# Kernel tuning notes

Measured on AMD Instinct MI355X. Metric: run time of the kernel, lower is better.

## Reference

```python
import jax
import jax.numpy as jnp
from jax import lax
import numpy as np

D_MODEL = 1024
BATCH = 16
SEQ = 256
DEPTH = 2
DEC_BATCH = 2
DEC_SEQ = 4096
PAST_LEN = 512

GRID_W = 64
Q_BLOCK = 128
ROPE_THETA = 10000.0
EPS = 1e-6

GQA_HEADS = 8
GQA_KV_HEADS = 2
GQA_REP = GQA_HEADS // GQA_KV_HEADS
GQA_HEAD_DIM = 64
GQA_WIDTH = GQA_HEADS * GQA_HEAD_DIM
GQA_KV_WIDTH = GQA_KV_HEADS * GQA_HEAD_DIM
GLA_HEADS = 4
GLA_DK = 64
GLA_DV = 128
GLA_WIDTH = GLA_HEADS * GLA_DV
GLA_K_WIDTH = GLA_HEADS * GLA_DK
GLA_RANK = 16
GLA_NORMALIZER = 16.0
GLA_CHUNK = 64
MLA_HEADS = 4
MLA_Q_LORA = 256
MLA_KV_LORA = 256
MLA_NOPE_DIM = 64
MLA_ROPE_DIM = 32
MLA_V_DIM = 128
MLA_WIDTH = MLA_HEADS * MLA_V_DIM

IN_SPLITS = (GQA_WIDTH, GQA_KV_WIDTH, GQA_KV_WIDTH, GQA_WIDTH,
             GLA_K_WIDTH, GLA_K_WIDTH, GLA_WIDTH, GLA_WIDTH, GLA_RANK, GLA_RANK,
             MLA_Q_LORA, MLA_KV_LORA, MLA_ROPE_DIM, MLA_WIDTH,
             D_MODEL, D_MODEL, D_MODEL)
N_IN = sum(IN_SPLITS)


def rms_norm(x, g):
    xf = x.astype(jnp.float32)
    y = xf * lax.rsqrt(jnp.mean(xf * xf, axis=-1, keepdims=True) + EPS)
    return (y * g.astype(jnp.float32)).astype(x.dtype)


def rope_1d(x, pos):
    half = x.shape[-1] // 2
    freqs = ROPE_THETA ** (-jnp.arange(half, dtype=jnp.float32) / half)
    ang = pos[:, None] * freqs
    ang = ang.reshape((1, ang.shape[0]) + (1,) * (x.ndim - 3) + (half,))
    cos, sin = jnp.cos(ang), jnp.sin(ang)
    xf = x.astype(jnp.float32)
    x1, x2 = xf[..., :half], xf[..., half:]
    return jnp.concatenate([x1 * cos - x2 * sin, x1 * sin + x2 * cos], axis=-1).astype(x.dtype)


def axial_rope(x, row, col):
    h = x.shape[-1] // 2
    return jnp.concatenate([rope_1d(x[..., :h], row), rope_1d(x[..., h:], col)], axis=-1)


def block_attention(q, k, v):
    b, nq, g, r, dq = q.shape
    dv = v.shape[-1]
    scale = dq ** -0.5
    qb = q.reshape(b, nq // Q_BLOCK, Q_BLOCK, g, r, dq).swapaxes(0, 1)

    def one_block(qi):
        s = jnp.einsum('bqgrd,bkgd->bgrqk', qi, k).astype(jnp.float32) * scale
        p = jax.nn.softmax(s, axis=-1).astype(v.dtype)
        return jnp.einsum('bgrqk,bkgv->bqgrv', p, v)

    o = lax.map(one_block, qb)
    return o.swapaxes(0, 1).reshape(b, nq, g * r, dv)


def gla_chunked(q, k, v, log_a, s0):
    b, n, h, dk = q.shape
    dv = v.shape[-1]
    nc = n // GLA_CHUNK

    def chunks(t):
        return t.astype(jnp.float32).reshape((b, nc, GLA_CHUNK) + t.shape[2:]).swapaxes(0, 1)

    mask = jnp.tril(jnp.ones((GLA_CHUNK, GLA_CHUNK), dtype=bool))[None, :, :, None, None]

    def step(s, inp):
        qc, kc, vc, gc = inp
        cum = jnp.cumsum(gc, axis=1)
        last = cum[:, -1]
        o_inter = jnp.einsum('bchk,bhkv->bchv', qc * jnp.exp(cum), s)
        decay = jnp.exp(jnp.where(mask, cum[:, :, None] - cum[:, None, :], -jnp.inf))
        att = jnp.einsum('bihk,bjhk,bijhk->bhij', qc, kc, decay)
        o_intra = jnp.einsum('bhij,bjhv->bihv', att, vc)
        s_new = jnp.exp(last)[..., None] * s + jnp.einsum(
            'bjhk,bjhv->bhkv', kc * jnp.exp(last[:, None] - cum), vc)
        return s_new, o_inter + o_intra

    s_fin, o = lax.scan(step, s0.astype(jnp.float32), (chunks(q), chunks(k), chunks(v), chunks(log_a)))
    return o.swapaxes(0, 1).reshape(b, n, h, dv), s_fin


def gla_bidirectional(q, k, v, la_f, la_b, s0_f, s0_b):
    flip = lambda t: jnp.flip(t, axis=1)
    o_f, s_f = gla_chunked(q, k, v, la_f, s0_f)
    o_b, s_b = gla_chunked(flip(q), flip(k), flip(v), flip(la_b), s0_b)
    return o_f + flip(o_b), s_f, s_b


def modulation(cond, w, b):
    m = (jax.nn.silu(cond) @ w + b)[..., None, :]
    return jnp.split(m, 3, axis=-1)


def mixer(h, p, pos, cache):
    bsz, n, _ = h.shape
    z = h @ p['w_in']
    offs = [int(i) for i in np.cumsum(IN_SPLITS)[:-1]]
    (qa, ka, va, ga, qg, kg, vg, gg, rf, rb,
     qlat, kvlat, kr, gc, m1, m2, m3) = jnp.split(z, offs, axis=-1)
    is_ctx = cache is None

    qa = rms_norm(qa.reshape(bsz, n, GQA_KV_HEADS, GQA_REP, GQA_HEAD_DIM), p['g_q_norm'])
    ka = rms_norm(ka.reshape(bsz, n, GQA_KV_HEADS, GQA_HEAD_DIM), p['g_k_norm'])
    va = va.reshape(bsz, n, GQA_KV_HEADS, GQA_HEAD_DIM)
    if is_ctx:
        k_all, v_all = ka, va
    else:
        row, col = pos
        qa = axial_rope(qa, row, col)
        k_all = jnp.concatenate([cache['gqa_k'].astype(h.dtype), axial_rope(ka, row, col)], axis=1)
        v_all = jnp.concatenate([cache['gqa_v'].astype(h.dtype), va], axis=1)
    y_a = block_attention(qa, k_all, v_all).reshape(bsz, n, GQA_WIDTH)
    y_a = (y_a * jax.nn.silu(ga)) @ p['w_o_gqa']

    qg = qg.reshape(bsz, n, GLA_HEADS, GLA_DK) * (GLA_DK ** -0.5)
    kg = kg.reshape(bsz, n, GLA_HEADS, GLA_DK)
    vg = vg.reshape(bsz, n, GLA_HEADS, GLA_DV)
    la_f = jax.nn.log_sigmoid((rf @ p['w_gla_decay_fwd'] + p['b_gla_decay_fwd']).astype(jnp.float32))
    la_b = jax.nn.log_sigmoid((rb @ p['w_gla_decay_bwd'] + p['b_gla_decay_bwd']).astype(jnp.float32))
    la_f = la_f.reshape(bsz, n, GLA_HEADS, GLA_DK) / GLA_NORMALIZER
    la_b = la_b.reshape(bsz, n, GLA_HEADS, GLA_DK) / GLA_NORMALIZER
    if is_ctx:
        s0_f = jnp.zeros((bsz, GLA_HEADS, GLA_DK, GLA_DV), jnp.float32)
        s0_b = s0_f
    else:
        s0_f, s0_b = cache['gla_fwd'], cache['gla_bwd']
    o_g, s_f, s_b = gla_bidirectional(qg, kg, vg, la_f, la_b, s0_f, s0_b)
    o_g = rms_norm(o_g.astype(h.dtype), p['g_gla_out']).reshape(bsz, n, GLA_WIDTH)
    y_b = (o_g * jax.nn.silu(gg)) @ p['w_o_gla']

    cq = (rms_norm(qlat, p['g_mla_q']) @ p['w_mla_uq']).reshape(bsz, n, MLA_HEADS, MLA_NOPE_DIM + MLA_ROPE_DIM)
    q_nope, q_rope = cq[..., :MLA_NOPE_DIM], cq[..., MLA_NOPE_DIM:]
    ckv = rms_norm(kvlat, p['g_mla_kv'])
    if is_ctx:
        ckv_all, kr_all = ckv, kr
    else:
        q_rope = axial_rope(q_rope, row, col)
        kr_lat = axial_rope(kr[:, :, None, :], row, col)[:, :, 0]
        ckv_all = jnp.concatenate([cache['mla_ckv'].astype(h.dtype), ckv], axis=1)
        kr_all = jnp.concatenate([cache['mla_krope'].astype(h.dtype), kr_lat], axis=1)
    nk = ckv_all.shape[1]
    kv = (ckv_all @ p['w_mla_ukv']).reshape(bsz, nk, MLA_HEADS, MLA_NOPE_DIM + MLA_V_DIM)
    k_nope, v_c = kv[..., :MLA_NOPE_DIM], kv[..., MLA_NOPE_DIM:]
    k_c = jnp.concatenate(
        [k_nope, jnp.broadcast_to(kr_all[:, :, None, :], (bsz, nk, MLA_HEADS, MLA_ROPE_DIM))], axis=-1)
    q_c = jnp.concatenate([q_nope, q_rope], axis=-1)[:, :, :, None, :]
    y_c = block_attention(q_c, k_c, v_c).reshape(bsz, n, MLA_WIDTH)
    y_c = (y_c * jax.nn.silu(gc)) @ p['w_o_mla']

    merged = jax.nn.sigmoid(m1) * y_a + jax.nn.sigmoid(m2) * y_b + jax.nn.sigmoid(m3) * y_c
    out = merged @ p['w_out']
    ctx_tensors = (ka, va, ckv, kr, s_f, s_b) if is_ctx else None
    return out, ctx_tensors


def setup_inputs(seed: int = 0) -> dict:
    key = jax.random.key(seed)
    keys = iter(jax.random.split(key, 40))
    L, D = DEPTH, D_MODEL

    def nrm(shape, scale):
        return jax.random.normal(next(keys), shape, jnp.float32) * scale

    return {
        'x_prompt': nrm((BATCH, SEQ, D), 1.0),
        'x_sample': nrm((DEC_BATCH, DEC_SEQ, D), 1.0),
        'cache_gqa_k': nrm((DEC_BATCH, DEPTH, PAST_LEN, GQA_KV_HEADS, GQA_HEAD_DIM), 1.0),
        'cache_gqa_v': nrm((DEC_BATCH, DEPTH, PAST_LEN, GQA_KV_HEADS, GQA_HEAD_DIM), 1.0),
        'cache_mla_ckv': nrm((DEC_BATCH, DEPTH, PAST_LEN, MLA_KV_LORA), 1.0),
        'cache_mla_krope': nrm((DEC_BATCH, DEPTH, PAST_LEN, MLA_ROPE_DIM), 1.0),
        'state_gla_fwd': nrm((DEC_BATCH, DEPTH, GLA_HEADS, GLA_DK, GLA_DV), 0.5),
        'state_gla_bwd': nrm((DEC_BATCH, DEPTH, GLA_HEADS, GLA_DK, GLA_DV), 0.5),
        'c': nrm((DEC_BATCH, D), 1.0),
        'c_ctx': nrm((D,), 1.0),
        'w_mod': nrm((L, D, 3 * D), 0.5 * D ** -0.5),
        'b_mod': nrm((L, 3 * D), 0.02),
        'g_pre': 1.0 + nrm((L, D), 0.02),
        'g_post': 1.0 + nrm((L, D), 0.02),
        'w_in': nrm((L, D, N_IN), D ** -0.5),
        'g_q_norm': 1.0 + nrm((L, GQA_HEAD_DIM), 0.02),
        'g_k_norm': 1.0 + nrm((L, GQA_HEAD_DIM), 0.02),
        'w_gla_decay_fwd': nrm((L, GLA_RANK, GLA_K_WIDTH), GLA_RANK ** -0.5),
        'b_gla_decay_fwd': nrm((L, GLA_K_WIDTH), 0.1),
        'w_gla_decay_bwd': nrm((L, GLA_RANK, GLA_K_WIDTH), GLA_RANK ** -0.5),
        'b_gla_decay_bwd': nrm((L, GLA_K_WIDTH), 0.1),
        'g_gla_out': 1.0 + nrm((L, GLA_DV), 0.02),
        'g_mla_q': 1.0 + nrm((L, MLA_Q_LORA), 0.02),
        'g_mla_kv': 1.0 + nrm((L, MLA_KV_LORA), 0.02),
        'w_mla_uq': nrm((L, MLA_Q_LORA, MLA_HEADS * (MLA_NOPE_DIM + MLA_ROPE_DIM)), MLA_Q_LORA ** -0.5),
        'w_mla_ukv': nrm((L, MLA_KV_LORA, MLA_HEADS * (MLA_NOPE_DIM + MLA_V_DIM)), MLA_KV_LORA ** -0.5),
        'w_o_gqa': nrm((L, GQA_WIDTH, D), GQA_WIDTH ** -0.5),
        'w_o_gla': nrm((L, GLA_WIDTH, D), GLA_WIDTH ** -0.5),
        'w_o_mla': nrm((L, MLA_WIDTH, D), MLA_WIDTH ** -0.5),
        'w_out': nrm((L, D, D), D ** -0.5),
    }

# ... rest of the reference not shown
```

## Files before the change

kernel.hip:

```cpp
#include <hip/hip_runtime.h>
#include <hip/hip_cooperative_groups.h>
#include <cstdio>
namespace cg = cooperative_groups;

typedef unsigned short bfr;
typedef __attribute__((ext_vector_type(8))) short bf16x8;
typedef __attribute__((ext_vector_type(4))) float f32x4;
typedef __attribute__((ext_vector_type(4))) unsigned u32x4;
typedef __attribute__((ext_vector_type(2))) unsigned u32x2;

#define NROWS 12288
#define NCTX 4096
#define ZLD 6976
#define LDT 72
#define SMEM_SHORTS (4 * 128 * LDT)

#define C_QA 0
#define C_KA 512
#define C_VA 640
#define C_GA 768
#define C_QG 1280
#define C_KG 1536
#define C_VG 1792
#define C_GG 2304
// ... 243 lines not shown
#pragma unroll
    for (int i = 0; i < QI; i++) glds16(qp[i] + T * 32, nb_ + 4096 + i * 2048 + tid * 8);
  };
  issue(0);
  issue(1);
  issue(2);
  const int pos = (g ^ (((l15 >> 3) & 1) * 3)) * 8;
  for (int kt = 0; kt < nk; kt++) {
    if (kt + 2 < nk) {
      if (QI == 2) asm volatile("s_waitcnt vmcnt(8)" ::: "memory"); else asm volatile("s_waitcnt vmcnt(6)" ::: "memory");
    } else if (kt + 1 < nk) {
      if (QI == 2) asm volatile("s_waitcnt vmcnt(4)" ::: "memory"); else asm volatile("s_waitcnt vmcnt(3)" ::: "memory");
    } else {
      asm volatile("s_waitcnt vmcnt(0)" ::: "memory");
    }
    __builtin_amdgcn_s_barrier();
    if (kt + 3 < nk) issue(kt + 3);
    const bfr* Ps = sm + (kt & 3) * STG;
    const bfr* Qs = Ps + 4096;
    bf16x8 pf[4], qf[NQ];
#pragma unroll
    for (int m = 0; m < 4; m++) pf[m] = *(const bf16x8*)(Ps + (wr * 64 + m * 16 + l15) * 32 + pos);
#pragma unroll
    for (int n = 0; n < NQ; n++) qf[n] = *(const bf16x8*)(Qs + (wc * 16 * NQ + n * 16 + l15) * 32 + pos);
#pragma unroll
    for (int m = 0; m < 4; m++)
#pragma unroll
      for (int n = 0; n < NQ; n++) acc[m][n] = mfma16(pf[m], qf[n], acc[m][n]);
  }
  __syncthreads();
}

__device__ __forceinline__ void gemm256x128(const bfr* __restrict__ P, long ldp, int pmax,
                                            const bfr* __restrict__ Q, long ldq, int K,
                                            f32x4 (&acc)[8][4], bfr* sm, int mode = 0) {
  const int tid = TIDX, lane = tid & 63, wid = tid >> 6;
  const int wr = wid >> 1, wc = wid & 1;
  const int l15 = lane & 15, g = lane >> 4;
  const bfr* pp[4];
  const bfr* qp[2];
  {
    const int r0 = tid >> 2;
    const int c = (tid & 3) ^ (((tid >> 5) & 1) * 3);
#pragma unroll
    for (int i = 0; i < 4; i++) pp[i] = P + (long)min(r0 + 64 * i, pmax - 1) * ldp + c * 8;
#pragma unroll
    for (int i = 0; i < 2; i++) qp[i] = Q + (long)(r0 + 64 * i) * ldq + c * 8;
  }
  const int nk = K >> 5;
#define GEMMW_ISSUE(T)                                                   \
  do {                                                                   \
    bfr* nb_ = sm + ((T) % 3) * 12288;                                   \
    glds16(pp[0] + (T) * 32, nb_ + tid * 8);                             \
    glds16(pp[1] + (T) * 32, nb_ + 2048 + tid * 8);                      \
    glds16(pp[2] + (T) * 32, nb_ + 4096 + tid * 8);                      \
    glds16(pp[3] + (T) * 32, nb_ + 6144 + tid * 8);                      \
    glds16(qp[0] + (T) * 32, nb_ + 8192 + tid * 8);                      \
    glds16(qp[1] + (T) * 32, nb_ + 10240 + tid * 8);                     \
  } while (0)
  GEMMW_ISSUE(0);
  GEMMW_ISSUE(1);
  const int pos = (g ^ (((l15 >> 3) & 1) * 3)) * 8;
  int st = 0;
  for (int kt = 0; kt < nk; kt++) {
    if (kt + 1 < nk) asm volatile("s_waitcnt vmcnt(6)" ::: "memory");
    else asm volatile("s_waitcnt vmcnt(0)" ::: "memory");
    __builtin_amdgcn_s_barrier();
    if (kt + 2 < nk && mode != 1) GEMMW_ISSUE(kt + 2);
    const bfr* Ps = sm + st * 12288;
    const bfr* Qs = Ps + 8192;
    st = (st == 2) ? 0 : st + 1;
    bf16x8 qf[4], pf[8];
#pragma unroll
    for (int n = 0; n < 4; n++) qf[n] = *(const bf16x8*)(Qs + (wc * 64 + n * 16 + l15) * 32 + pos);
#pragma unroll
    for (int m = 0; m < 8; m++) pf[m] = *(const bf16x8*)(Ps + (wr * 128 + m * 16 + l15) * 32 + pos);
#pragma unroll
    for (int m = 0; m < 8; m++)
#pragma unroll
      for (int n = 0; n < 4; n++) acc[m][n] = mfma16(pf[m], qf[n], acc[m][n]);
    __builtin_amdgcn_sched_group_barrier(0x100, 6, 0);
#pragma unroll
    for (int i = 0; i < 6; i++) {
      __builtin_amdgcn_sched_group_barrier(0x008, 4, 0);
      __builtin_amdgcn_sched_group_barrier(0x100, 1, 0);
    }
    __builtin_amdgcn_sched_group_barrier(0x008, 8, 0);
  }
#undef GEMMW_ISSUE
  __syncthreads();
}

__device__ __forceinline__ void phase_s0(const Params& p, bfr* sm) {
  const int tid = TIDX;
  float* rope = (float*)(p.ws + WS_ROPE);
  for (int idx = blockIdx.x * 256 + tid; idx < 1536; idx += gridDim.x * 256) {
    if (idx < 1024) {
      int pos = idx >> 4, i = idx & 15;
      float fr = powf(10000.f, -(float)i / 16.f);
      float a = (float)pos * fr;
      rope[idx] = cosf(a);
      rope[1024 + idx] = sinf(a);
    } else {
      int j = idx - 1024;
      int pos = j >> 3, i = j & 7;
      float fr = powf(10000.f, -(float)i / 8.f);
      float a = (float)pos * fr;
      rope[2048 + j] = cosf(a);
      rope[2560 + j] = sinf(a);
    }
  }
  float* smf = (float*)sm;
  float* modp = (float*)(p.ws + WS_MODP);
  for (int it = blockIdx.x; it < 768; it += gridDim.x) {
    int l = it / 384, rem = it % 384, cgp = rem >> 3, ks = rem & 7;
    int col = cgp * 64 + (tid & 63), kq = tid >> 6;
    const float* w = p.in[10] + (long)l * 1024 * 3072 + col;
    float a0 = 0.f, a1 = 0.f, a2 = 0.f;
    int k0 = ks * 128 + kq * 32;
#pragma unroll 8
    for (int k = k0; k < k0 + 32; k++) {
      float wv = w[(long)k * 3072];
      a0 += siluf(p.in[9][k]) * wv;
      a1 += siluf(p.in[8][k]) * wv;
      a2 += siluf(p.in[8][1024 + k]) * wv;
    }
    smf[(kq * 3 + 0) * 64 + (tid & 63)] = a0;
    smf[(kq * 3 + 1) * 64 + (tid & 63)] = a1;
    smf[(kq * 3 + 2) * 64 + (tid & 63)] = a2;
    __syncthreads();
    if (tid < 192) {
      int c = tid >> 6, cc = tid & 63;
      float s = smf[(0 * 3 + c) * 64 + cc] + smf[(1 * 3 + c) * 64 + cc] + smf[(2 * 3 + c) * 64 + cc] + smf[(3 * 3 + c) * 64 + cc];
      modp[((ks * 2 + l) * 3 + c) * 3072 + cgp * 64 + cc] = s;
    }
    __syncthreads();
  }
}

__device__ __forceinline__ void phase_s1(const Params& p) {
  float* modp = (float*)(p.ws + WS_MODP);
  float* mod = (float*)(p.ws + WS_MOD);
  for (int idx = blockIdx.x * 256 + TIDX; idx < 2 * 3 * 3072; idx += gridDim.x * 256) {
    int l = idx / 9216, n = idx % 3072;
    float s = p.in[11][l * 3072 + n];
#pragma unroll
    for (int ks = 0; ks < 8; ks++) s += modp[ks * 18432 + idx];
    mod[idx] = s;
  }
}

__device__ __forceinline__ void wconv_tile(const float* __restrict__ src, int K, int N, bfr* __restrict__ dst,
                                           int tk, int tn, float* smf) {
  const int tid = TIDX;
  const int n = tid & 63, kb = tid >> 6;
#pragma unroll
  for (int i = 0; i < 16; i++) {
    int k = kb + 4 * i;
    smf[k * 65 + n] = src[(long)(tk * 64 + k) * N + tn * 64 + n];
  }
  __syncthreads();
#pragma unroll
  for (int i = 0; i < 16; i++) {
    int idx = tid + 256 * i;
    int nn = idx >> 6, k = idx & 63;
    dst[(long)(tn * 64 + nn) * K + tk * 64 + k] = f2bf(smf[k * 65 + nn]);
  }
  __syncthreads();
}

#define WCONV_ITEMS 2456
__device__ __forceinline__ void wconv_phase(const Params& p, int l, bfr* sm) {
  float* smf = (float*)sm;
  for (int item0 = blockIdx.x; item0 < WCONV_ITEMS; item0 += gridDim.x) {
    int item = item0;
    const float* src;
    bfr* dst;
    int K, N, tk, tn;
    if (item < 1744) {
      src = p.in[14] + (long)l * 1024 * 6976; K = 1024; N = 6976; dst = (bfr*)(p.ws + WS_WIN); tk = item & 15; tn = item >> 4;
    } else if (item < 1768) {
      item -= 1744;
      src = p.in[24] + (long)l * 256 * 384; K = 256; N = 384; dst = (bfr*)(p.ws + WS_WUQ); tk = item & 3; tn = item >> 2;
    } else if (item < 1816) {
      item -= 1768;
      src = p.in[25] + (long)l * 256 * 768; K = 256; N = 768; dst = (bfr*)(p.ws + WS_WUKV); tk = item & 3; tn = item >> 2;
    } else if (item < 2200) {
      item -= 1816;
      int w = item >> 7, it = item & 127;
      src = (w == 0 ? p.in[26] : (w == 1 ? p.in[27] : p.in[28])) + (long)l * 512 * 1024;
      K = 512; N = 1024; dst = (bfr*)(p.ws + WS_WOA + (unsigned long)w * 1048576ul); tk = it & 7; tn = it >> 3;
    } else {
      item -= 2200;
      src = p.in[29] + (long)l * 1024 * 1024; K = 1024; N = 1024; dst = (bfr*)(p.ws + WS_WOUT); tk = item & 15; tn = item >> 4;
    }
    wconv_tile(src, K, N, dst, tk, tn, smf);
  }
}

__device__ __forceinline__ void phase_prenorm0(const Params& p) {
  const int lane = TIDX & 63;
  const float* mod = (const float*)(p.ws + WS_MOD);
  bfr* H = (bfr*)(p.ws + WS_R1);
  for (int row = blockIdx.x * 4 + (TIDX >> 6); row < NROWS; row += gridDim.x * 4) {
    const float* x = xrow(p, row);
    const float* md = mod + (0 * 3 + row_cond(row)) * 3072;
    float4 v[4];
    float ss = 0.f;
#pragma unroll
    for (int i = 0; i < 4; i++) {
      v[i] = *(const float4*)(x + i * 256 + lane * 4);
      ss += v[i].x * v[i].x + v[i].y * v[i].y + v[i].z * v[i].z + v[i].w * v[i].w;
    }
    ss = wave_sum(ss);
    float rs = rsqrtf(ss * (1.f / 1024.f) + 1e-6f);
#pragma unroll
    for (int i = 0; i < 4; i++) {
      int n = i * 256 + lane * 4;
      float4 g = *(const float4*)(p.in[12] + n);
      float4 sh = *(const float4*)(md + n);
      float4 sc = *(const float4*)(md + 1024 + n);
      float h0 = v[i].x * rs * g.x * (1.f + sc.x) + sh.x;
      float h1 = v[i].y * rs * g.y * (1.f + sc.y) + sh.y;
      float h2 = v[i].z * rs * g.z * (1.f + sc.z) + sh.z;
      float h3 = v[i].w * rs * g.w * (1.f + sc.w) + sh.w;
      u32x2 o;
      o.x = pack2(h0, h1);
      o.y = pack2(h2, h3);
      *(u32x2*)(H + (long)row * 1024 + n) = o;
    }
  }
}

__device__ __forceinline__ unsigned xcc_id() { return (unsigned)__builtin_amdgcn_s_getreg((3 << 11) | 20) & 7u; }
template <class CountF>
__device__ __forceinline__ int xq_take(unsigned* ctr, int& q, int& tried, unsigned first, CountF cnt) {
  unsigned j = first;
  for (;;) {
    if (j < (unsigned)cnt(q)) return (q << 20) | (int)j;
    q = (q + 1) & 7;
    if (++tried >= 8) return -1;
    j = atomicAdd(ctr + q * 16, 1u);
  }
}

__device__ __forceinline__ void phase_inproj(const Params& p, int l, bfr* sm, int* s_item, int slot) {
  const bfr* H = (const bfr*)(p.ws + WS_R1);
  const bfr* W = (const bfr*)(p.ws + WS_WIN);
  bfr* Z = (bfr*)(p.ws + WS_Z);
  const int tid = TIDX;
  const int lane = tid & 63, wid = tid >> 6, wr = wid >> 1, wc = wid & 1;
  unsigned* ctr = (unsigned*)(p.ws + WS_CTR) + slot * 128;
  auto cnt = [](int q) { return 96 * ((28 * (q + 1)) / 8 - (28 * q) / 8); };
  int q = (int)xcc_id(), tried = 0;
  unsigned nxt = 0;
  if (tid == 0) nxt = atomicAdd(ctr + q * 16, 1u);
  for (;;) {
    if (tid == 0) *s_item = xq_take(ctr, q, tried, nxt, cnt);
    __syncthreads();
    const int it = *s_item;
    __syncthreads();
    if (it < 0) break;
    const int qq = it >> 20, j = it & 0xfffff;
    if (tid == 0) nxt = atomicAdd(ctr + q * 16, 1u);
    const int tn0 = (28 * qq) / 8, w = (28 * (qq + 1)) / 8 - tn0;
    const int tm = j / w, tn = tn0 + j % w;
    f32x4 acc[8][4];
#pragma unroll
    for (int a = 0; a < 8; a++)
#pragma unroll
      for (int b = 0; b < 4; b++) acc[a][b] = (f32x4){0.f, 0.f, 0.f, 0.f};
#ifdef PROBE_GMODE
    { int mode = (slot >= 6) ? PROBE_GMODE : 0; asm volatile("" : "+s"(mode));
#ifdef PROBE_DEGEN
      if (slot >= 6) gemm256x128(W, 1024, 256, H, 1024, 1024, acc, sm, mode); else
#endif
      gemm256x128(W + (long)tn * 256 * 1024, 1024, ZLD - tn * 256, H + (long)tm * 128 * 1024, 1024, 1024, acc, sm, mode); }
#else
    gemm256x128(W + (long)tn * 256 * 1024, 1024, ZLD - tn * 256, H + (long)tm * 128 * 1024, 1024, 1024, acc, sm);
#endif
    {
      const int g = lane >> 4, l15 = lane & 15;
#pragma unroll
      for (int pi = 0; pi < 8; pi++)
#pragma unroll
        for (int qi = 0; qi < 4; qi++) {
          u32x2 o;
          o.x = pack2(acc[pi][qi][0], acc[pi][qi][1]);
          o.y = pack2(acc[pi][qi][2], acc[pi][qi][3]);
          *(u32x2*)(sm + (wc * 64 + qi * 16 + l15) * 264 + wr * 128 + pi * 16 + g * 4) = o;
        }
      __syncthreads();
      const int ncol = min(32, (ZLD - tn * 256) >> 3);
#pragma unroll
      for (int i = 0; i < 16; i++) {
        int c = tid + 256 * i;
        int row = c >> 5, c16 = c & 31;
        if (c16 < ncol)
          *(u32x4*)(Z + (long)(tm * 128 + row) * ZLD + tn * 256 + c16 * 8) = *(const u32x4*)(sm + row * 264 + c16 * 8);
      }
      __syncthreads();
    }
  }
}

__device__ __forceinline__ void unpack8(u32x4 v, float* x) {
  x[0] = lo16(v.x); x[1] = hi16(v.x); x[2] = lo16(v.y); x[3] = hi16(v.y);
  x[4] = lo16(v.z); x[5] = hi16(v.z); x[6] = lo16(v.w); x[7] = hi16(v.w);
}
__device__ __forceinline__ u32x4 pack8(const float* y) {
  u32x4 o;
  o.x = pack2(y[0], y[1]); o.y = pack2(y[2], y[3]); o.z = pack2(y[4], y[5]); o.w = pack2(y[6], y[7]);
  return o;
}

__device__ __forceinline__ void phase_rowpost(const Params& p, int l) {
  const int lane = TIDX & 63;
  bfr* Z = (bfr*)(p.ws + WS_Z);
  const float* rope = (const float*)(p.ws + WS_ROPE);
// ... 475 lines not shown
      gla_att(wid, g, l15, Qe, Ke, Att);
    }
    __syncthreads();
    {
      bf16x8 aa[2], qa[2];
#pragma unroll
      for (int kk = 0; kk < 2; kk++) {
        aa[kk] = *(const bf16x8*)(Att + (16 * wid + l15) * LDT + kk * 32 + g * 8);
        qa[kk] = *(const bf16x8*)(Qe + (16 * wid + l15) * LDT + kk * 32 + g * 8);
      }
#pragma unroll
      for (int nv = 0; nv < NVT; nv++) {
        f32x4 oc = (f32x4){0.f, 0.f, 0.f, 0.f};
#pragma unroll
        for (int kk = 0; kk < 2; kk++) {
          bf16x8 vb = *(const bf16x8*)(Vt + (16 * nv + l15) * LDT + kk * 32 + g * 8);
          oc = mfma16(aa[kk], vb, oc);
          bf16x8 sb = *(const bf16x8*)(St + (16 * nv + l15) * LDT + kk * 32 + g * 8);
          oc = mfma16(qa[kk], sb, oc);
        }
#pragma unroll
        for (int r = 0; r < 4; r++) {
          int i = 16 * wid + 4 * g + r;
          int tok = dir ? (N - 1 - (c * 64 + i)) : (c * 64 + i);
          OG[(long)(rowbase + tok) * 512 + h * 128 + vs0 + 16 * nv + l15] = f2bf(oc[r]);
        }
      }
    }
    __syncthreads();
#pragma unroll
    for (int mv = 0; mv < NVT; mv++) {
      st[mv] = stn[mv];
#pragma unroll
      for (int r = 0; r < 4; r++) St[(16 * mv + 4 * g + r) * LDT + 16 * wid + l15] = f2bf(st[mv][r]);
    }
  }
  __syncthreads();
  if (!lat) {
    float* so = p.out + (dir ? O_SB : O_SF) + ((long)((seq * 2 + l) * 4 + h)) * 8192 + (long)(16 * wid + l15) * 128 + vs0;
#pragma unroll
    for (int mv = 0; mv < NVT; mv++)
      *(float4*)(so + 16 * mv + 4 * g) = make_float4(st[mv][0], st[mv][1], st[mv][2], st[mv][3]);
  }
}

__device__ __forceinline__ void phase_mla_up(const Params& p, int l, bfr* sm) {
  bfr* Z = (bfr*)(p.ws + WS_Z);
  const float* rope = (const float*)(p.ws + WS_ROPE);
  const int lane = TIDX & 63, wid = TIDX >> 6, wr = wid >> 1, wc = wid & 1;
  const int g = lane >> 4;
  for (int t = blockIdx.x; t < 288 + 624 + 1024; t += gridDim.x) {
    if (t >= 912) {
      int i = t - 912;
      gla_prep_item(p, l, i >> 9, (i >> 7) & 3, (i >> 6) & 1, i & 63, sm);
      continue;
    }
    f32x4 acc[4][4];
#pragma unroll
    for (int a = 0; a < 4; a++)
#pragma unroll
      for (int b = 0; b < 4; b++) acc[a][b] = (f32x4){0.f, 0.f, 0.f, 0.f};
    if (t < 288) {
      int tn = t % 3, tm = t / 3;
      gemm128((const bfr*)(p.ws + WS_WUQ) + (long)tn * 128 * 256, 256, 128, Z + (long)tm * 128 * ZLD + C_QL, ZLD, 128, 256,
              acc, sm);
      bfr* CQ = (bfr*)(p.ws + WS_CQ);
      const float qs = 0.10206207261596577f * 1.4426950408889634f;
#pragma unroll
      for (int pi = 0; pi < 4; pi++) {
        int nb = tn * 128 + wr * 64 + pi * 16;
        int wb = nb % 96;
        bool ropet = wb >= 64;
        int part = (wb - 64) >> 4;
#pragma unroll
        for (int qi = 0; qi < 4; qi++) {
          int tok = tm * 128 + wc * 64 + qi * 16 + (lane & 15);
          float y[4] = {acc[pi][qi][0], acc[pi][qi][1], acc[pi][qi][2], acc[pi][qi][3]};
          if (ropet) {
            bool lat = tok >= NCTX;
            int tl = (tok - NCTX) & 4095;
            int pos = part ? (tl & 63) : (tl >> 6);
            bool hi = (g & 2) != 0;
            int i0 = (g & 1) * 4;
#pragma unroll
            for (int r = 0; r < 4; r++) {
              float yp = __shfl_xor(y[r], 32);
              float c = rope[2048 + pos * 8 + i0 + r], s = rope[2560 + pos * 8 + i0 + r];
              float yr = hi ? (yp * s + y[r] * c) : (y[r] * c - yp * s);
              y[r] = lat ? yr : y[r];
            }
          }
          u32x2 o;
          o.x = pack2(y[0] * qs, y[1] * qs);
          o.y = pack2(y[2] * qs, y[3] * qs);
          *(u32x2*)(CQ + (long)tok * 384 + nb + g * 4) = o;
        }
      }
    } else {
      int t2 = t - 288;
      int tn = t2 % 6, tm = t2 / 6;
      const bfr* Q;
      long ldq;
      long kbase, vbase;
      int nk, key0;
      if (tm < 32) {
        Q = Z + (long)tm * 128 * ZLD + C_KV;
        ldq = ZLD;
        int s = tm >> 1;
        key0 = (tm & 1) * 128;
        nk = 256;
        kbase = (long)s * (4 * 256 * 64);
        vbase = (long)s * 131072;
      } else {
        int r = (tm - 32) * 128;
        int b = r / 4608, within = r % 4608;
        key0 = within;
        nk = 4608;
        kbase = 16l * (4 * 256 * 64) + (long)b * (4 * 4608 * 64);
        vbase = 16l * 131072 + (long)b * (4 * 128 * 4608);
        if (within < 512) {
          Q = (const bfr*)(p.ws + WS_CKVC) + (long)(b * 512 + within) * 256;
          ldq = 256;
        } else {
          Q = Z + (long)(NCTX + b * 4096 + within - 512) * ZLD + C_KV;
          ldq = ZLD;
        }
      }
      gemm128((const bfr*)(p.ws + WS_WUKV) + (long)tn * 128 * 256, 256, 128, Q, ldq, 128, 256, acc, sm);
      bfr* KN = (bfr*)(p.ws + WS_KNOPE);
      bfr* VTC = (bfr*)(p.ws + WS_VTC);
#pragma unroll
      for (int pi = 0; pi < 4; pi++) {
        int n0 = tn * 128 + wr * 64 + pi * 16 + g * 4;
        int head = n0 / 192, w = n0 % 192;
#pragma unroll
        for (int qi = 0; qi < 4; qi++) {
          int key = key0 + wc * 64 + qi * 16 + (lane & 15);
          if (w < 64) {
            u32x2 o;
            o.x = pack2(acc[pi][qi][0], acc[pi][qi][1]);
            o.y = pack2(acc[pi][qi][2], acc[pi][qi][3]);
            *(u32x2*)(KN + kbase + ((long)head * nk + key) * 64 + w) = o;
          } else {
#pragma unroll
            for (int r = 0; r < 4; r++)
              VTC[vbase + ((long)head * 128 + (w - 64) + r) * nk + key] = f2bf(acc[pi][qi][r]);
          }
        }
      }
    }
  }
}

template <int DQ, int DV, bool MLA>
__device__ __forceinline__ void attn_item(const Params& p, int seq, int head, int qblk, bfr* sm, int dry, int amode = 0) {
  constexpr int KLD = DQ + 8;
  constexpr int KSZ = 64 * KLD;
  constexpr int VSZ = DV * LDT;
  constexpr int BUF = KSZ + VSZ;
  constexpr int NKK = DQ / 32;
  constexpr int NDV = DV / 16;
  constexpr int NVL = DV / 32;
  const int tid = TIDX, lane = tid & 63, wid = tid >> 6, g = lane >> 4, l15 = lane & 15;
  bfr* Z = (bfr*)(p.ws + WS_Z);
  const bool lat = seq >= 16;
  const int b = seq - 16;
  const int nk = lat ? 4608 : 256;
  const int rowbase = lat ? NCTX + b * 4096 : seq * 256;
  const int nkt = nk >> 6;

  bf16x8 qf[2][NKK];
#pragma unroll
  for (int qb = 0; qb < 2; qb++) {
    int qrow = rowbase + qblk * 128 + wid * 32 + qb * 16 + l15;
    const bfr* qp = MLA ? ((const bfr*)(p.ws + WS_CQ) + (long)qrow * 384 + head * 96) : (Z + (long)qrow * ZLD + C_QA + head * 64);
#pragma unroll
    for (int kk = 0; kk < NKK; kk++) qf[qb][kk] = *(const bf16x8*)(qp + kk * 32 + g * 8);
  }

  u32x4 rk[2], rkr, rv[NVL];
  auto prefetch = [&](int kt) {
    int k0 = kt * 64;
    bool cache = lat && (k0 < 512);
    int tokrow0 = lat ? (NCTX + b * 4096 + k0 - 512) : (seq * 256 + k0);
    if (!MLA) {
      int kvh = head >> 2;
#pragma unroll
      for (int i = 0; i < 2; i++) {
        int c = tid + 256 * i;
        int kr_ = c >> 3, ch = c & 7;
        const bfr* src = cache ? ((const bfr*)(p.ws + WS_KCA) + (long)(b * 512 + k0 + kr_) * 128 + kvh * 64 + ch * 8)
                               : (Z + (long)(tokrow0 + kr_) * ZLD + C_KA + kvh * 64 + ch * 8);
        rk[i] = *(const u32x4*)src;
      }
      long vb = lat ? (16l * 32768 + (long)b * (2 * 64 * 4608)) : ((long)seq * 32768);
#pragma unroll
      for (int i = 0; i < NVL; i++) {
        int c = tid + 256 * i;
        int dv = c >> 3, ch = c & 7;
        rv[i] = *(const u32x4*)((const bfr*)(p.ws + WS_VTA) + vb + (long)(kvh * 64 + dv) * nk + k0 + ch * 8);
      }
    } else {
      long kb = lat ? (16l * (4 * 256 * 64) + (long)b * (4 * 4608 * 64)) : ((long)seq * (4 * 256 * 64));
#pragma unroll
      for (int i = 0; i < 2; i++) {
        int c = tid + 256 * i;
        int kr_ = c >> 3, ch = c & 7;
        rk[i] = *(const u32x4*)((const bfr*)(p.ws + WS_KNOPE) + kb + ((long)head * nk + k0 + kr_) * 64 + ch * 8);
      }
      {
        int kr_ = tid >> 2, ch = tid & 3;
        const bfr* src = cache ? ((const bfr*)(p.ws + WS_KRC) + (long)(b * 512 + k0 + kr_) * 32 + ch * 8)
                               : (Z + (long)(tokrow0 + kr_) * ZLD + C_KR + ch * 8);
        rkr = *(const u32x4*)src;
      }
      long vb = lat ? (16l * 131072 + (long)b * (4 * 128 * 4608)) : ((long)seq * 131072);
#pragma unroll
      for (int i = 0; i < NVL; i++) {
        int c = tid + 256 * i;
        int dv = c >> 3, ch = c & 7;
        rv[i] = *(const u32x4*)((const bfr*)(p.ws + WS_VTC) + vb + (long)(head * 128 + dv) * nk + k0 + ch * 8);
      }
    }
  };

  f32x4 o[2][NDV];
#pragma unroll
  for (int qb = 0; qb < 2; qb++)
#pragma unroll
    for (int d = 0; d < NDV; d++) o[qb][d] = (f32x4){0.f, 0.f, 0.f, 0.f};
  float mrun[2] = {0.f, 0.f};
  f32x4 lacc[2] = {(f32x4){0.f, 0.f, 0.f, 0.f}, (f32x4){0.f, 0.f, 0.f, 0.f}};
  const bf16x8 ones = (bf16x8){(short)0x3F80, (short)0x3F80, (short)0x3F80, (short)0x3F80, (short)0x3F80, (short)0x3F80, (short)0x3F80, (short)0x3F80};

  prefetch(0);
  for (int kt = 0; kt < nkt; kt++) {
    bfr* Ks = sm + (kt & 1) * BUF;
    bfr* Vs = Ks + KSZ;
    if (amode != 1) {
#pragma unroll
    for (int i = 0; i < 2; i++) {
      int c = tid + 256 * i;
      *(u32x4*)(Ks + (c >> 3) * KLD + (c & 7) * 8) = rk[i];
    }
    if (MLA) *(u32x4*)(Ks + (tid >> 2) * KLD + 64 + (tid & 3) * 8) = rkr;
#pragma unroll
    for (int i = 0; i < NVL; i++) {
      int c = tid + 256 * i;
      *(u32x4*)(Vs + (c >> 3) * LDT + (c & 7) * 8) = rv[i];
    }
    }
    __syncthreads();
    if (kt + 1 < nkt && amode != 1) prefetch(kt + 1);
    if (amode == 2) continue;

    f32x4 s[2][4];
#pragma unroll
    for (int t = 0; t < 4; t++) {
      s[0][t] = (f32x4){-mrun[0], -mrun[0], -mrun[0], -mrun[0]};
      s[1][t] = (f32x4){-mrun[1], -mrun[1], -mrun[1], -mrun[1]};
      int krow = 32 * (t >> 1) + 8 * (l15 >> 2) + 4 * (t & 1) + (l15 & 3);
#pragma unroll
      for (int kk = 0; kk < NKK; kk++) {
        bf16x8 kf = *(const bf16x8*)(Ks + krow * KLD + kk * 32 + g * 8);
        s[0][t] = mfma16(kf, qf[0][kk], s[0][t]);
        s[1][t] = mfma16(kf, qf[1][kk], s[1][t]);
      }
    }
    bf16x8 pf[2][2];
#pragma unroll
    for (int qb = 0; qb < 2; qb++) {
      float mt = s[qb][0][0];
#pragma unroll
      for (int t = 0; t < 4; t++)
#pragma unroll
        for (int r = 0; r < 4; r++) mt = fmaxf(mt, s[qb][t][r]);
      if (__builtin_amdgcn_ballot_w64(mt > 8.f) != 0ull) {
        mt = fmaxf(mt, __shfl_xor(mt, 16));
        mt = fmaxf(mt, __shfl_xor(mt, 32));
        const bool need = mt > 8.f;
        const float dm = need ? mt : 0.f;
        const float alpha = __builtin_amdgcn_exp2f(-dm);
        mrun[qb] += dm;
        lacc[qb] *= alpha;
#pragma unroll
        for (int d = 0; d < NDV; d++) o[qb][d] *= alpha;
#pragma unroll
        for (int t = 0; t < 4; t++) s[qb][t] -= dm;
      }
#pragma unroll
      for (int t = 0; t < 4; t++)
#pragma unroll
        for (int r = 0; r < 4; r++) s[qb][t][r] = __builtin_amdgcn_exp2f(s[qb][t][r]);
#pragma unroll
      for (int sx = 0; sx < 2; sx++) {
        u32x4 u;
        u.x = pack2(s[qb][2 * sx][0], s[qb][2 * sx][1]);
        u.y = pack2(s[qb][2 * sx][2], s[qb][2 * sx][3]);
        u.z = pack2(s[qb][2 * sx + 1][0], s[qb][2 * sx + 1][1]);
        u.w = pack2(s[qb][2 * sx + 1][2], s[qb][2 * sx + 1][3]);
        pf[qb][sx] = *(bf16x8*)&u;
      }
    }
#pragma unroll
    for (int d = 0; d < NDV; d++) {
#pragma unroll
      for (int sx = 0; sx < 2; sx++) {
        bf16x8 vf = *(const bf16x8*)(Vs + (d * 16 + l15) * LDT + sx * 32 + g * 8);
        o[0][d] = mfma16(vf, pf[0][sx], o[0][d]);
        o[1][d] = mfma16(vf, pf[1][sx], o[1][d]);
      }
    }
#pragma unroll
    for (int sx = 0; sx < 2; sx++) {
      lacc[0] = mfma16(ones, pf[0][sx], lacc[0]);
      lacc[1] = mfma16(ones, pf[1][sx], lacc[1]);
    }
  }
  __syncthreads();
#pragma unroll
  for (int qb = 0; qb < 2; qb++) {
    float inv = 1.f / lacc[qb][0];
    int qrow = rowbase + qblk * 128 + wid * 32 + qb * 16 + l15;
    bfr* gp = Z + (long)qrow * ZLD + (MLA ? C_GC : C_GA) + head * DV + g * 4;
#pragma unroll
    for (int d = 0; d < NDV; d++) {
      u32x2 gr = *(const u32x2*)(gp + d * 16);
      float y0 = o[qb][d][0] * inv * siluf(lo16(gr.x));
      float y1 = o[qb][d][1] * inv * siluf(hi16(gr.x));
      float y2 = o[qb][d][2] * inv * siluf(lo16(gr.y));
      float y3 = o[qb][d][3] * inv * siluf(hi16(gr.y));
      u32x2 ov;
      ov.x = pack2(y0, y1);
      ov.y = pack2(y2, y3);
      if (!dry) *(u32x2*)(gp + d * 16) = ov;
    }
  }
}

__device__ __forceinline__ void phase_mixers(const Params& p, int l, bfr* sm, int* s_item, int dry) {
  unsigned* ctr = (unsigned*)(p.ws + WS_CTR) + (2 + l + 2 * dry) * 128;
  auto cnt = [](int) { return 180; };
  int q = (int)xcc_id(), tried = 0;
  for (;;) {
    if (TIDX == 0) {
      unsigned first = atomicAdd(ctr + q * 16, 1u);
      *s_item = xq_take(ctr, q, tried, first, cnt);
    }
    __syncthreads();
    const int it = *s_item;
    __syncthreads();
    if (it < 0) break;
    const int x = it >> 20, j = it & 0xfffff;
    int kind, a0, a1, a2, a3 = 0;
    if (j < 4) {
      int idx = x * 4 + j;
      kind = 3; a0 = idx >> 4; a1 = (idx >> 2) & 3; a2 = (idx >> 1) & 1; a3 = idx & 1;
    } else if (j < 36) {
      kind = 1; a0 = 16 + (x >> 2); a1 = x & 3; a2 = j - 4;
    } else if (j < 100) {
      int i = j - 36;
      kind = 2; a0 = 16 + (x >> 2); a1 = ((x >> 1) & 1) * 4 + (x & 1) * 2 + (i >> 5); a2 = i & 31;
    } else if (j < 132) {
      int i = j - 100;
      kind = 0; a0 = 2 * x + (i >> 4); a1 = (i >> 2) & 3; a2 = (i >> 1) & 1; a3 = i & 1;
    } else if (j < 148) {
      int i = j - 132;
      kind = 1; a0 = 2 * x + (i >> 3); a1 = (i >> 1) & 3; a2 = i & 1;
    } else {
      int i = j - 148;
      kind = 2; a0 = 2 * x + (i >> 4); a1 = (i >> 1) & 7; a2 = i & 1;
    }
#ifdef PROBE_MIXKIND
    if (dry && ((PROBE_MIXKIND == 1) != (kind == 0 || kind == 3))) continue;
#endif
    if (kind == 0) gla_item<64>(p, l, a0, a1, a2, a3, sm);
    else if (kind == 3) gla_chain_item(p, l, a0, a1, a2, a3, sm);
#ifdef PROBE_AMODE
    else if (kind == 1) { int am = dry ? PROBE_AMODE : 0; attn_item<96, 128, true>(p, a0, a1, a2, sm, dry, am); }
    else { int am = dry ? PROBE_AMODE : 0; attn_item<64, 64, false>(p, a0, a1, a2, sm, dry, am); }
#else
    else if (kind == 1) attn_item<96, 128, true>(p, a0, a1, a2, sm, dry);
    else attn_item<64, 64, false>(p, a0, a1, a2, sm, dry);
#endif
  }
}

__device__ __forceinline__ void phase_gla_out(const Params& p, int l) {
  const int lane = TIDX & 63;
  bfr* Z = (bfr*)(p.ws + WS_Z);
  const bfr* OF = (const bfr*)(p.ws + WS_R1);
  const bfr* OB = OF + (long)NROWS * 512;
  for (int row = blockIdx.x * 4 + (TIDX >> 6); row < NROWS; row += gridDim.x * 4) {
    float a[8], c[8], gt[8];
    unpack8(*(const u32x4*)(OF + (long)row * 512 + lane * 8), a);
    unpack8(*(const u32x4*)(OB + (long)row * 512 + lane * 8), c);
    bfr* gp = Z + (long)row * ZLD + C_GG + lane * 8;
    unpack8(*(const u32x4*)gp, gt);
    float ss = 0.f;
#pragma unroll
    for (int e = 0; e < 8; e++) {
      a[e] = bf2f(f2bf(a[e] + c[e]));
      ss += a[e] * a[e];
    }
    ss += __shfl_xor(ss, 1); ss += __shfl_xor(ss, 2); ss += __shfl_xor(ss, 4); ss += __shfl_xor(ss, 8);
    float rs = rsqrtf(ss * (1.f / 128.f) + 1e-6f);
    const float* gg = p.in[21] + l * 128 + (lane & 15) * 8;
#pragma unroll
    for (int e = 0; e < 8; e++) a[e] = a[e] * rs * gg[e] * siluf(gt[e]);
    *(u32x4*)gp = pack8(a);
  }
}

template <int NQ>
__device__ __forceinline__ void merge_tile(const Params& p, bfr* sm, int tn, int tok0) {
  bfr* Z = (bfr*)(p.ws + WS_Z);
  bfr* MG = (bfr*)(p.ws + WS_R1);
  const int lane = TIDX & 63, wid = TIDX >> 6, wr = wid >> 1, wc = wid & 1, g = lane >> 4;
  f32x4 totl[4][NQ];
#pragma unroll
  for (int a = 0; a < 4; a++)
#pragma unroll
    for (int b = 0; b < NQ; b++) totl[a][b] = (f32x4){0.f, 0.f, 0.f, 0.f};
#pragma unroll 1
  for (int seg = 0; seg < 3; seg++) {
    f32x4 acc[4][NQ];
#pragma unroll
    for (int a = 0; a < 4; a++)
#pragma unroll
      for (int b = 0; b < NQ; b++) acc[a][b] = (f32x4){0.f, 0.f, 0.f, 0.f};
    int ycol = seg == 0 ? C_GA : (seg == 1 ? C_GG : C_GC);
    int mcol = C_M1 + seg * 1024;
    const bfr* W = (const bfr*)(p.ws + WS_WOA + (unsigned long)seg * 1048576ul) + (long)tn * 128 * 512;
    gemm128q<NQ>(W, 512, Z + (long)tok0 * ZLD + ycol, ZLD, 512, acc, sm);
#pragma unroll
    for (int pi = 0; pi < 4; pi++) {
      int n0 = tn * 128 + wr * 64 + pi * 16 + g * 4;
#pragma unroll
      for (int qi = 0; qi < NQ; qi++) {
        int tok = tok0 + wc * 16 * NQ + qi * 16 + (lane & 15);
        u32x2 mr = *(const u32x2*)(Z + (long)tok * ZLD + mcol + n0);
        totl[pi][qi][0] += sigmf(lo16(mr.x)) * acc[pi][qi][0];
        totl[pi][qi][1] += sigmf(hi16(mr.x)) * acc[pi][qi][1];
        totl[pi][qi][2] += sigmf(lo16(mr.y)) * acc[pi][qi][2];
        totl[pi][qi][3] += sigmf(hi16(mr.y)) * acc[pi][qi][3];
      }
    }
  }
#pragma unroll
  for (int pi = 0; pi < 4; pi++) {
    int n0 = tn * 128 + wr * 64 + pi * 16 + g * 4;
#pragma unroll
    for (int qi = 0; qi < NQ; qi++) {
      int tok = tok0 + wc * 16 * NQ + qi * 16 + (lane & 15);
      u32x2 o;
      o.x = pack2(totl[pi][qi][0], totl[pi][qi][1]);
      o.y = pack2(totl[pi][qi][2], totl[pi][qi][3]);
      *(u32x2*)(MG + (long)tok * 1024 + n0) = o;
    }
  }
}

__device__ __forceinline__ void phase_merge(const Params& p, bfr* sm) {
  for (int t = blockIdx.x; t < 1024; t += gridDim.x) {
    if (t < 512) {
      merge_tile<4>(p, sm, t & 7, (t >> 3) * 128);
    } else {
      int u = t - 512;
      int full = 512 + (u >> 1);
      merge_tile<2>(p, sm, full & 7, (full >> 3) * 128 + (u & 1) * 64);
    }
  }
}

template <int NQ>
__device__ __forceinline__ void outproj_tile(const Params& p, bfr* sm, int tn, int tok0) {
  const bfr* MG = (const bfr*)(p.ws + WS_R1);
  float* OUT = (float*)(p.ws + WS_Z);
  const int lane = TIDX & 63, wid = TIDX >> 6, wr = wid >> 1, wc = wid & 1, g = lane >> 4;
  f32x4 acc[4][NQ];
#pragma unroll
  for (int a = 0; a < 4; a++)
#pragma unroll
    for (int b = 0; b < NQ; b++) acc[a][b] = (f32x4){0.f, 0.f, 0.f, 0.f};
  gemm128q<NQ>((const bfr*)(p.ws + WS_WOUT) + (long)tn * 128 * 1024, 1024, MG + (long)tok0 * 1024, 1024, 1024, acc, sm);
#pragma unroll
  for (int pi = 0; pi < 4; pi++) {
    int n0 = tn * 128 + wr * 64 + pi * 16 + g * 4;
#pragma unroll
    for (int qi = 0; qi < NQ; qi++) {
      int tok = tok0 + wc * 16 * NQ + qi * 16 + (lane & 15);
      *(float4*)(OUT + (long)tok * 1024 + n0) = make_float4(acc[pi][qi][0], acc[pi][qi][1], acc[pi][qi][2], acc[pi][qi][3]);
    }
  }
}
__device__ __forceinline__ void phase_outproj(const Params& p, bfr* sm) {
  for (int t = blockIdx.x; t < 1024; t += gridDim.x) {
    if (t < 512) {
      outproj_tile<4>(p, sm, t & 7, (t >> 3) * 128);
    } else {
      int u = t - 512;
      int full = 512 + (u >> 1);
      outproj_tile<2>(p, sm, full & 7, (full >> 3) * 128 + (u & 1) * 64);
    }
  }
}

__device__ __forceinline__ void phase_post(const Params& p, int l) {
  const int lane = TIDX & 63;
  const float* mod = (const float*)(p.ws + WS_MOD);
  const float* OUT = (const float*)(p.ws + WS_Z);
  bfr* H = (bfr*)(p.ws + WS_R1);
  for (int row = blockIdx.x * 4 + (TIDX >> 6); row < NROWS; row += gridDim.x * 4) {
    const float* x = (l == 0) ? xrow(p, row) : (p.out + (long)row * 1024);
    const float* md = mod + (l * 3 + row_cond(row)) * 3072;
    float4 v[4];
    float ss = 0.f;
#pragma unroll
    for (int i = 0; i < 4; i++) {
      v[i] = *(const float4*)(OUT + (long)row * 1024 + i * 256 + lane * 4);
      ss += v[i].x * v[i].x + v[i].y * v[i].y + v[i].z * v[i].z + v[i].w * v[i].w;
    }
    ss = wave_sum(ss);
    float rs = rsqrtf(ss * (1.f / 1024.f) + 1e-6f);
    float ss2 = 0.f;
#pragma unroll
    for (int i = 0; i < 4; i++) {
      int n = i * 256 + lane * 4;
      float4 g = *(const float4*)(p.in[13] + l * 1024 + n);
      float4 gt = *(const float4*)(md + 2048 + n);
      float4 xv = *(const float4*)(x + n);
      v[i].x = xv.x + gt.x * (v[i].x * rs * g.x);
      v[i].y = xv.y + gt.y * (v[i].y * rs * g.y);
      v[i].z = xv.z + gt.z * (v[i].z * rs * g.z);
      v[i].w = xv.w + gt.w * (v[i].w * rs * g.w);
      *(float4*)(p.out + (long)row * 1024 + n) = v[i];
      ss2 += v[i].x * v[i].x + v[i].y * v[i].y + v[i].z * v[i].z + v[i].w * v[i].w;
// ... 145 lines not shown
```

Baseline: 1.617 ms.

## Vectorise weight conversion, preload K/V fragments, split tail GQA blocks for balance

The fp32-to-bf16 weight transpose now reads float4, converts while writing to a bf16 LDS tile, and stores 16-byte chunks, which cuts global transactions. The attention kernel is templated on the number of 16-row query sub-blocks. K and V fragments are loaded from LDS into registers ahead of the MFMAs, and the first key tile skips the rescale exp. The last latent GQA query blocks are split into 64-row halves (new kind 4) so the dynamic work queue balances better, at the cost of more items, higher register pressure and duplicated K/V streaming.

```diff
diff --git a/kernel.hip b/kernel.hip
--- a/kernel.hip
+++ b/kernel.hip
@@ -419,19 +419,24 @@
 
 __device__ __forceinline__ void wconv_tile(const float* __restrict__ src, int K, int N, bfr* __restrict__ dst,
                                            int tk, int tn, float* smf) {
+  bfr* sT = (bfr*)smf;
   const int tid = TIDX;
-  const int n = tid & 63, kb = tid >> 6;
-#pragma unroll
-  for (int i = 0; i < 16; i++) {
-    int k = kb + 4 * i;
-    smf[k * 65 + n] = src[(long)(tk * 64 + k) * N + tn * 64 + n];
+  const int n4 = (tid & 15) * 4, kb = tid >> 4;
+#pragma unroll
+  for (int i = 0; i < 4; i++) {
+    int k = kb + 16 * i;
+    float4 v = *(const float4*)(src + (long)(tk * 64 + k) * N + tn * 64 + n4);
+    sT[(n4 + 0) * 72 + k] = f2bf(v.x);
+    sT[(n4 + 1) * 72 + k] = f2bf(v.y);
+    sT[(n4 + 2) * 72 + k] = f2bf(v.z);
+    sT[(n4 + 3) * 72 + k] = f2bf(v.w);
   }
   __syncthreads();
 #pragma unroll
-  for (int i = 0; i < 16; i++) {
-    int idx = tid + 256 * i;
-    int nn = idx >> 6, k = idx & 63;
-    dst[(long)(tn * 64 + nn) * K + tk * 64 + k] = f2bf(smf[k * 65 + nn]);
+  for (int i = 0; i < 2; i++) {
+    int c = tid + 256 * i;
+    int n = c >> 3, kc = c & 7;
+    *(u32x4*)(dst + (long)(tn * 64 + n) * K + tk * 64 + kc * 8) = *(const u32x4*)(sT + n * 72 + kc * 8);
   }
   __syncthreads();
 }
@@ -1213,8 +1218,8 @@
   }
 }
 
-template <int DQ, int DV, bool MLA>
-__device__ __forceinline__ void attn_item(const Params& p, int seq, int head, int qblk, bfr* sm, int dry, int amode = 0) {
+template <int DQ, int DV, bool MLA, int NQB>
+__device__ __forceinline__ void attn_item(const Params& p, int seq, int head, int qoff, bfr* sm, int dry, int amode = 0) {
   constexpr int KLD = DQ + 8;
   constexpr int KSZ = 64 * KLD;
   constexpr int VSZ = DV * LDT;
@@ -1230,10 +1235,10 @@
   const int rowbase = lat ? NCTX + b * 4096 : seq * 256;
   const int nkt = nk >> 6;
 
-  bf16x8 qf[2][NKK];
-#pragma unroll
-  for (int qb = 0; qb < 2; qb++) {
-    int qrow = rowbase + qblk * 128 + wid * 32 + qb * 16 + l15;
+  bf16x8 qf[NQB][NKK];
+#pragma unroll
+  for (int qb = 0; qb < NQB; qb++) {
+    int qrow = rowbase + qoff + wid * (16 * NQB) + qb * 16 + l15;
     const bfr* qp = MLA ? ((const bfr*)(p.ws + WS_CQ) + (long)qrow * 384 + head * 96) : (Z + (long)qrow * ZLD + C_QA + head * 64);
 #pragma unroll
     for (int kk = 0; kk < NKK; kk++) qf[qb][kk] = *(const bf16x8*)(qp + kk * 32 + g * 8);
@@ -1285,13 +1290,15 @@
     }
   };
 
-  f32x4 o[2][NDV];
-#pragma unroll
-  for (int qb = 0; qb < 2; qb++)
+  f32x4 o[NQB][NDV];
+#pragma unroll
+  for (int qb = 0; qb < NQB; qb++)
 #pragma unroll
     for (int d = 0; d < NDV; d++) o[qb][d] = (f32x4){0.f, 0.f, 0.f, 0.f};
-  float mrun[2] = {0.f, 0.f};
-  f32x4 lacc[2] = {(f32x4){0.f, 0.f, 0.f, 0.f}, (f32x4){0.f, 0.f, 0.f, 0.f}};
+  float mrun[NQB];
+  f32x4 lacc[NQB];
+#pragma unroll
+  for (int qb = 0; qb < NQB; qb++) { mrun[qb] = 0.f; lacc[qb] = (f32x4){0.f, 0.f, 0.f, 0.f}; }
   const bf16x8 ones = (bf16x8){(short)0x3F80, (short)0x3F80, (short)0x3F80, (short)0x3F80, (short)0x3F80, (short)0x3F80, (short)0x3F80, (short)0x3F80};
 
   prefetch(0);
@@ -1315,33 +1322,49 @@
     if (kt + 1 < nkt && amode != 1) prefetch(kt + 1);
     if (amode == 2) continue;
 
-    f32x4 s[2][4];
+    f32x4 s[NQB][4];
+    bf16x8 kfr[4][NKK];
+#pragma unroll
+    for (int t = 0; t < 2; t++) {
+      int krow = 32 * (t >> 1) + 8 * (l15 >> 2) + 4 * (t & 1) + (l15 & 3);
+#pragma unroll
+      for (int kk = 0; kk < NKK; kk++) kfr[t][kk] = *(const bf16x8*)(Ks + krow * KLD + kk * 32 + g * 8);
+    }
 #pragma unroll
     for (int t = 0; t < 4; t++) {
-      s[0][t] = (f32x4){-mrun[0], -mrun[0], -mrun[0], -mrun[0]};
-      s[1][t] = (f32x4){-mrun[1], -mrun[1], -mrun[1], -mrun[1]};
-      int krow = 32 * (t >> 1) + 8 * (l15 >> 2) + 4 * (t & 1) + (l15 & 3);
+#pragma unroll
+      for (int qb = 0; qb < NQB; qb++) s[qb][t] = (f32x4){-mrun[qb], -mrun[qb], -mrun[qb], -mrun[qb]};
+      if (t + 2 < 4) {
+        int krow = 32 * ((t + 2) >> 1) + 8 * (l15 >> 2) + 4 * ((t + 2) & 1) + (l15 & 3);
+#pragma unroll
+        for (int kk = 0; kk < NKK; kk++) kfr[t + 2][kk] = *(const bf16x8*)(Ks + krow * KLD + kk * 32 + g * 8);
+      }
 #pragma unroll
       for (int kk = 0; kk < NKK; kk++) {
-        bf16x8 kf = *(const bf16x8*)(Ks + krow * KLD + kk * 32 + g * 8);
-        s[0][t] = mfma16(kf, qf[0][kk], s[0][t]);
-        s[1][t] = mfma16(kf, qf[1][kk], s[1][t]);
-      }
-    }
-    bf16x8 pf[2][2];
-#pragma unroll
-    for (int qb = 0; qb < 2; qb++) {
+#pragma unroll
+        for (int qb = 0; qb < NQB; qb++) s[qb][t] = mfma16(kfr[t][kk], qf[qb][kk], s[qb][t]);
+      }
+    }
+    bf16x8 vfr[4][2];
+#pragma unroll
+    for (int d = 0; d < 4; d++)
+#pragma unroll
+      for (int sx = 0; sx < 2; sx++) vfr[d][sx] = *(const bf16x8*)(Vs + (d * 16 + l15) * LDT + sx * 32 + g * 8);
+    bf16x8 pf[NQB][2];
+#pragma unroll
+    for (int qb = 0; qb < NQB; qb++) {
       float mt = s[qb][0][0];
 #pragma unroll
       for (int t = 0; t < 4; t++)
 #pragma unroll
         for (int r = 0; r < 4; r++) mt = fmaxf(mt, s[qb][t][r]);
-      if (__builtin_amdgcn_ballot_w64(mt > 8.f) != 0ull) {
+      const bool first = (kt == 0);
+      if (first || __builtin_amdgcn_ballot_w64(mt > 8.f) != 0ull) {
         mt = fmaxf(mt, __shfl_xor(mt, 16));
         mt = fmaxf(mt, __shfl_xor(mt, 32));
-        const bool need = mt > 8.f;
+        const bool need = first || mt > 8.f;
         const float dm = need ? mt : 0.f;
-        const float alpha = __builtin_amdgcn_exp2f(-dm);
+        const float alpha = first ? 1.f : __builtin_amdgcn_exp2f(-dm);
         mrun[qb] += dm;
         lacc[qb] *= alpha;
 #pragma unroll
@@ -1367,22 +1390,26 @@
     for (int d = 0; d < NDV; d++) {
 #pragma unroll
       for (int sx = 0; sx < 2; sx++) {
-        bf16x8 vf = *(const bf16x8*)(Vs + (d * 16 + l15) * LDT + sx * 32 + g * 8);
-        o[0][d] = mfma16(vf, pf[0][sx], o[0][d]);
-        o[1][d] = mfma16(vf, pf[1][sx], o[1][d]);
+#pragma unroll
+        for (int qb = 0; qb < NQB; qb++) o[qb][d] = mfma16(vfr[d & 3][sx], pf[qb][sx], o[qb][d]);
+      }
+      if (d + 4 < NDV) {
+#pragma unroll
+        for (int sx = 0; sx < 2; sx++)
+          vfr[d & 3][sx] = *(const bf16x8*)(Vs + ((d + 4) * 16 + l15) * LDT + sx * 32 + g * 8);
       }
     }
 #pragma unroll
     for (int sx = 0; sx < 2; sx++) {
-      lacc[0] = mfma16(ones, pf[0][sx], lacc[0]);
-      lacc[1] = mfma16(ones, pf[1][sx], lacc[1]);
+#pragma unroll
+      for (int qb = 0; qb < NQB; qb++) lacc[qb] = mfma16(ones, pf[qb][sx], lacc[qb]);
     }
   }
   __syncthreads();
 #pragma unroll
-  for (int qb = 0; qb < 2; qb++) {
+  for (int qb = 0; qb < NQB; qb++) {
     float inv = 1.f / lacc[qb][0];
-    int qrow = rowbase + qblk * 128 + wid * 32 + qb * 16 + l15;
+    int qrow = rowbase + qoff + wid * (16 * NQB) + qb * 16 + l15;
     bfr* gp = Z + (long)qrow * ZLD + (MLA ? C_GC : C_GA) + head * DV + g * 4;
 #pragma unroll
     for (int d = 0; d < NDV; d++) {
@@ -1401,7 +1428,7 @@
 
 __device__ __forceinline__ void phase_mixers(const Params& p, int l, bfr* sm, int* s_item, int dry) {
   unsigned* ctr = (unsigned*)(p.ws + WS_CTR) + (2 + l + 2 * dry) * 128;
-  auto cnt = [](int) { return 180; };
+  auto cnt = [](int) { return 184; };
   int q = (int)xcc_id(), tried = 0;
   for (;;) {
     if (TIDX == 0) {
@@ -1418,32 +1445,32 @@
       int idx = x * 4 + j;
       kind = 3; a0 = idx >> 4; a1 = (idx >> 2) & 3; a2 = (idx >> 1) & 1; a3 = idx & 1;
     } else if (j < 36) {
-      kind = 1; a0 = 16 + (x >> 2); a1 = x & 3; a2 = j - 4;
-    } else if (j < 100) {
+      kind = 1; a0 = 16 + (x >> 2); a1 = x & 3; a2 = (j - 4) * 128;
+    } else if (j < 96) {
       int i = j - 36;
-      kind = 2; a0 = 16 + (x >> 2); a1 = ((x >> 1) & 1) * 4 + (x & 1) * 2 + (i >> 5); a2 = i & 31;
-    } else if (j < 132) {
-      int i = j - 100;
+      kind = 2; a0 = 16 + (x >> 2); a1 = ((x >> 1) & 1) * 4 + (x & 1) * 2 + (i >> 5); a2 = (i & 31) * 128;
+    } else if (j < 104) {
+      int k = j - 96;
+      int i = 60 + (k >> 1);
+      kind = 4; a0 = 16 + (x >> 2); a1 = ((x >> 1) & 1) * 4 + (x & 1) * 2 + (i >> 5); a2 = (i & 31) * 128 + (k & 1) * 64;
+    } else if (j < 136) {
+      int i = j - 104;
       kind = 0; a0 = 2 * x + (i >> 4); a1 = (i >> 2) & 3; a2 = (i >> 1) & 1; a3 = i & 1;
-    } else if (j < 148) {
-      int i = j - 132;
-      kind = 1; a0 = 2 * x + (i >> 3); a1 = (i >> 1) & 3; a2 = i & 1;
+    } else if (j < 152) {
+      int i = j - 136;
+      kind = 1; a0 = 2 * x + (i >> 3); a1 = (i >> 1) & 3; a2 = (i & 1) * 128;
     } else {
-      int i = j - 148;
-      kind = 2; a0 = 2 * x + (i >> 4); a1 = (i >> 1) & 7; a2 = i & 1;
+      int i = j - 152;
+      kind = 2; a0 = 2 * x + (i >> 4); a1 = (i >> 1) & 7; a2 = (i & 1) * 128;
     }
 #ifdef PROBE_MIXKIND
     if (dry && ((PROBE_MIXKIND == 1) != (kind == 0 || kind == 3))) continue;
 #endif
     if (kind == 0) gla_item<64>(p, l, a0, a1, a2, a3, sm);
     else if (kind == 3) gla_chain_item(p, l, a0, a1, a2, a3, sm);
-#ifdef PROBE_AMODE
-    else if (kind == 1) { int am = dry ? PROBE_AMODE : 0; attn_item<96, 128, true>(p, a0, a1, a2, sm, dry, am); }
-    else { int am = dry ? PROBE_AMODE : 0; attn_item<64, 64, false>(p, a0, a1, a2, sm, dry, am); }
-#else
-    else if (kind == 1) attn_item<96, 128, true>(p, a0, a1, a2, sm, dry);
-    else attn_item<64, 64, false>(p, a0, a1, a2, sm, dry);
-#endif
+    else if (kind == 1) attn_item<96, 128, true, 2>(p, a0, a1, a2, sm, dry);
+    else if (kind == 2) attn_item<64, 64, false, 2>(p, a0, a1, a2, sm, dry);
+    else attn_item<64, 64, false, 1>(p, a0, a1, a2, sm, dry);
   }
 }
 
```

Result: faster. 1.582 ms (-2.2%).
